# Kernel optimization log

Hardware: AMD Instinct MI355X
Metric: run time of the kernel (lower is better)

Reference implementation:

```python
"""Hybrid chunk-causal streaming encoder trunk, DEPTH layers, final RMSNorm.

Input  x: (BATCH, SEQ, D_MODEL) float32.  Output: (BATCH, SEQ, D_MODEL).
Even layers: parallel head groups of multi-head latent attention (MLA, low-rank
q / kv compression + decoupled rotary key, block-causal chunk mask) and
stick-breaking attention (no softmax, no positions, strictly causal), sharing one
combined input projection and one output projection (outputs concatenated).
Odd layers: chunked band attention (own chunk + 8 previous chunks) with a learned
per-head bias indexed by clipped relative distance.
Every layer: pre-RMSNorm -> mixer -> residual add, pre-RMSNorm -> SwiGLU -> residual add.
"""
import functools
import jax, jax.numpy as jnp
from jax import lax

D_MODEL = 1024
BATCH = 8
SEQ = 2048
DEPTH = 2

CHUNK = 64
Q_BLOCK = 128
MLA_HEADS = 8
MLA_NOPE = 64
MLA_ROPE = 32
MLA_V = 64
Q_LORA = 384
KV_LORA = 256
ROPE_THETA = 10000.0
SB_HEADS = 8
SB_DIM = 64
C_HEADS = 16
C_DIM = 64
LEFT_CHUNKS = 8
BAND = (LEFT_CHUNKS + 1) * CHUNK
REL_CLIP = 256
D_FF = -(-8 * D_MODEL // (3 * 256)) * 256
EVEN_IN = Q_LORA + KV_LORA + MLA_ROPE + 3 * SB_HEADS * SB_DIM
MIX_EVEN = MLA_HEADS * MLA_V + SB_HEADS * SB_DIM
MIX_ODD = C_HEADS * C_DIM
N_EVEN = (DEPTH + 1) // 2
N_ODD = DEPTH // 2
RMS_EPS = 1e-6


def rms_norm(x, g):
    x32 = x.astype(jnp.float32)
    y = x32 * lax.rsqrt(jnp.mean(x32 * x32, axis=-1, keepdims=True) + RMS_EPS)
    return (y * g.astype(jnp.float32)).astype(x.dtype)


def rope_tables(seq, dim):
    pos = jnp.arange(seq, dtype=jnp.float32)
    inv_freq = ROPE_THETA ** (-jnp.arange(0, dim, 2, dtype=jnp.float32) / dim)
    ang = pos[:, None] * inv_freq[None, :]
    return jnp.cos(ang), jnp.sin(ang)


def apply_rope(x, cos, sin):
    half = x.shape[-1] // 2
    c, s = cos.astype(x.dtype), sin.astype(x.dtype)
    x1, x2 = x[..., :half], x[..., half:]
    return jnp.concatenate([x1 * c - x2 * s, x2 * c + x1 * s], axis=-1)


def swiglu(u, w_gate, w_up, w_down):
    return (jax.nn.silu(u @ w_gate) * (u @ w_up)) @ w_down


def mla_stick_breaking_mixer(u, w_in, g_cq, w_uq, g_ckv, w_ukv, w_out):
    """Parallel head groups: MLA (8 heads) | stick-breaking (8 heads). u: (B,S,D)."""
    bsz, seq, _ = u.shape
    proj = u @ w_in
    o1 = Q_LORA
    o2 = o1 + KV_LORA
    o3 = o2 + MLA_ROPE
    nb = SB_HEADS * SB_DIM
    c_q, c_kv, k_r = proj[..., :o1], proj[..., o1:o2], proj[..., o2:o3]
    q_b = proj[..., o3:o3 + nb].reshape(bsz, seq, SB_HEADS, SB_DIM)
    k_b = proj[..., o3 + nb:o3 + 2 * nb].reshape(bsz, seq, SB_HEADS, SB_DIM)
    v_b = proj[..., o3 + 2 * nb:].reshape(bsz, seq, SB_HEADS, SB_DIM)

    cos, sin = rope_tables(seq, MLA_ROPE)
    q_a = (rms_norm(c_q, g_cq) @ w_uq).reshape(bsz, seq, MLA_HEADS, MLA_NOPE + MLA_ROPE)
    q_a = jnp.concatenate([q_a[..., :MLA_NOPE],
                           apply_rope(q_a[..., MLA_NOPE:], cos[:, None, :], sin[:, None, :])], axis=-1)
    kv = (rms_norm(c_kv, g_ckv) @ w_ukv).reshape(bsz, seq, MLA_HEADS, MLA_NOPE + MLA_V)
    k_rope = apply_rope(k_r, cos, sin)
    k_a = jnp.concatenate([kv[..., :MLA_NOPE],
                           jnp.broadcast_to(k_rope[:, :, None, :], (bsz, seq, MLA_HEADS, MLA_ROPE))], axis=-1)
    v_a = kv[..., MLA_NOPE:]
    scale_a = (MLA_NOPE + MLA_ROPE) ** -0.5
    scale_b = SB_DIM ** -0.5

    outs_a, outs_b = [], []
    for blk in range(seq // Q_BLOCK):
        t0 = blk * Q_BLOCK
        kend = t0 + Q_BLOCK
        t_pos = t0 + jnp.arange(Q_BLOCK)[:, None]
        s_pos = jnp.arange(kend)[None, :]
        s_a = jnp.einsum('bqhd,bkhd->bhqk', q_a[:, t0:kend], k_a[:, :kend]).astype(jnp.float32) * scale_a
        chunk_ok = (s_pos // CHUNK) <= (t_pos // CHUNK)
        p_a = jax.nn.softmax(jnp.where(chunk_ok, s_a, -jnp.inf), axis=-1)
        outs_a.append(jnp.einsum('bhqk,bkhd->bqhd', p_a.astype(v_a.dtype), v_a[:, :kend]))
        z = jnp.einsum('bqhd,bkhd->bhqk', q_b[:, t0:kend], k_b[:, :kend]).astype(jnp.float32) * scale_b
        before = s_pos < t_pos
        log_keep = jnp.where(before, jax.nn.log_sigmoid(-z), 0.0)
        log_between = lax.cumsum(log_keep, axis=3, reverse=True) - log_keep
        w_b = jnp.where(before, jnp.exp(jax.nn.log_sigmoid(z) + log_between), 0.0)
        outs_b.append(jnp.einsum('bhqk,bkhd->bqhd', w_b.astype(v_b.dtype), v_b[:, :kend]))

    o_a = jnp.concatenate(outs_a, axis=1).reshape(bsz, seq, MLA_HEADS * MLA_V)
    o_b = jnp.concatenate(outs_b, axis=1).reshape(bsz, seq, SB_HEADS * SB_DIM)
    return jnp.concatenate([o_a, o_b], axis=-1) @ w_out


def chunk_band_mixer(u, w_qkv, rel_bias, w_out):
    """Each chunk attends to itself and the previous LEFT_CHUNKS chunks. u: (B,S,D)."""
    bsz, seq, _ = u.shape
    n_chunks = seq // CHUNK
    qkv = (u @ w_qkv).reshape(bsz, n_chunks, CHUNK, 3, C_HEADS, C_DIM)
    q, k, v = qkv[:, :, :, 0], qkv[:, :, :, 1], qkv[:, :, :, 2]
    pad = ((0, 0), (LEFT_CHUNKS, 0), (0, 0), (0, 0), (0, 0))
    k_p = jnp.pad(k, pad)
    v_p = jnp.pad(v, pad)
    scores = jnp.concatenate(
        [jnp.einsum('bnqhd,bnkhd->bnhqk', q, k_p[:, i:i + n_chunks]) for i in range(LEFT_CHUNKS + 1)],
        axis=-1).astype(jnp.float32) * (C_DIM ** -0.5)
    q_in = jnp.arange(CHUNK)[:, None]
    j = jnp.arange(BAND)[None, :]
    rel = (LEFT_CHUNKS - j // CHUNK) * CHUNK + q_in - j % CHUNK
    bias = rel_bias[:, jnp.clip(rel, -REL_CLIP, REL_CLIP) + REL_CLIP]
    valid = (jnp.arange(n_chunks)[:, None] - LEFT_CHUNKS + j // CHUNK) >= 0
    scores = scores + bias.astype(jnp.float32)[None, None]
    p = jax.nn.softmax(jnp.where(valid[None, :, None, None, :], scores, -jnp.inf), axis=-1).astype(v.dtype)
    parts = [jnp.einsum('bnhqk,bnkhd->bnqhd', p[..., i * CHUNK:(i + 1) * CHUNK], v_p[:, i:i + n_chunks])
             for i in range(LEFT_CHUNKS + 1)]
    o = functools.reduce(jnp.add, parts)
    return o.reshape(bsz, seq, MIX_ODD) @ w_out


def setup_inputs(seed: int = 0) -> dict:
    key = jax.random.key(seed)
    ks = jax.random.split(key, 17)
    f32 = jnp.float32

    def nrm(k, shape, fan_in):
        return jax.random.normal(k, shape, f32) * (fan_in ** -0.5)

    def gain(k, shape):
        return 1.0 + 0.05 * jax.random.normal(k, shape, f32)

    return {
        "x": jax.random.normal(ks[0], (BATCH, SEQ, D_MODEL), f32),
        "ev_w_in": nrm(ks[1], (N_EVEN, D_MODEL, EVEN_IN), D_MODEL),
        "ev_g_cq": gain(ks[2], (N_EVEN, Q_LORA)),
        "ev_w_uq": nrm(ks[3], (N_EVEN, Q_LORA, MLA_HEADS * (MLA_NOPE + MLA_ROPE)), Q_LORA),
        "ev_g_ckv": gain(ks[4], (N_EVEN, KV_LORA)),
        "ev_w_ukv": nrm(ks[5], (N_EVEN, KV_LORA, MLA_HEADS * (MLA_NOPE + MLA_V)), KV_LORA),
        "ev_w_out": nrm(ks[6], (N_EVEN, MIX_EVEN, D_MODEL), MIX_EVEN),
        "od_w_qkv": nrm(ks[7], (N_ODD, D_MODEL, 3 * MIX_ODD), D_MODEL),
        "od_rel_bias": 0.1 * jax.random.normal(ks[8], (N_ODD, C_HEADS, 2 * REL_CLIP + 1), f32),
        "od_w_out": nrm(ks[9], (N_ODD, MIX_ODD, D_MODEL), MIX_ODD),
        "g_mix": gain(ks[10], (DEPTH, D_MODEL)),
        "g_ffn": gain(ks[11], (DEPTH, D_MODEL)),
        "w_gate": nrm(ks[12], (DEPTH, D_MODEL, D_FF), D_MODEL),
        "w_up": nrm(ks[13], (DEPTH, D_MODEL, D_FF), D_MODEL),
        "w_down": nrm(ks[14], (DEPTH, D_FF, D_MODEL), D_FF),
        "g_final": gain(ks[15], (D_MODEL,)),
    }


def reference(x, ev_w_in, ev_g_cq, ev_w_uq, ev_g_ckv, ev_w_ukv, ev_w_out,
              od_w_qkv, od_rel_bias, od_w_out, g_mix, g_ffn, w_gate, w_up, w_down, g_final):
    h = x
    for layer in range(DEPTH):
        u = rms_norm(h, g_mix[layer])
        if layer % 2 == 0:
            i = layer // 2
            h = h + mla_stick_breaking_mixer(u, ev_w_in[i], ev_g_cq[i], ev_w_uq[i],
                                             ev_g_ckv[i], ev_w_ukv[i], ev_w_out[i])
        else:
            i = layer // 2
            h = h + chunk_band_mixer(u, od_w_qkv[i], od_rel_bias[i], od_w_out[i])
        u = rms_norm(h, g_ffn[layer])
        h = h + swiglu(u, w_gate[layer], w_up[layer], w_down[layer])
    return rms_norm(h, g_final)
```

## Files before the change

kernel.hip:

```cpp
#include <hip/hip_runtime.h>
#include <hip/hip_cooperative_groups.h>
#include <cstdio>
#include <cstdint>
namespace cg = cooperative_groups;
#define REP_MLA 1
#define REP_SB 1
#define REP_BAND 1
#define REP_GU 1

#define LAS __attribute__((address_space(3)))
typedef unsigned short bf16_t;
typedef short bf16x8 __attribute__((ext_vector_type(8)));
typedef float f32x4 __attribute__((ext_vector_type(4)));
typedef float f32x2 __attribute__((ext_vector_type(2)));
typedef unsigned u32x4 __attribute__((ext_vector_type(4)));
typedef unsigned u32x2 __attribute__((ext_vector_type(2)));

constexpr int MTOK = 16384, SEQ = 2048, DM = 1024, DFF = 2816;
constexpr int NPROJ = 2208, NPROJ_P = 2304;
constexpr int C_CKV = 384, C_KR = 640, C_QB = 672, C_KB = 1184, C_VB = 1696;
constexpr int NQA = 768, NKVA = 1024, NQKV = 3072;
constexpr float RMS_EPS = 1e-6f;
constexpr float LOG2E = 1.4426950408889634f;
constexpr float QSCALE_A = 0.10206207261596577f * LOG2E;
constexpr float QSCALE_C = 0.125f * LOG2E;

constexpr size_t KiB = 1024, MiB = 1u << 20;
constexpr size_t WS_SSQ = 216 * MiB;
constexpr size_t WS_ROPE = 512 * KiB;
constexpr size_t WS_CTL = 768 * KiB, CTL_BYTES = 16 * KiB;
constexpr size_t WS_WIN = 1 * MiB;
constexpr size_t WS_WUQ = WS_WIN + (size_t)NPROJ_P * DM * 2;
constexpr size_t WS_WUKV = WS_WUQ + (size_t)NQA * 384 * 2;
constexpr size_t WS_WO0 = WS_WUKV + (size_t)NKVA * 256 * 2;
constexpr size_t WS_WGU0 = WS_WO0 + (size_t)DM * DM * 2;
constexpr size_t WS_WD0 = WS_WGU0 + (size_t)2 * DFF * DM * 2;
constexpr size_t WS_WQKV = WS_WD0 + (size_t)DM * DFF * 2;
constexpr size_t WS_WO1 = WS_WQKV + (size_t)NQKV * DM * 2;
constexpr size_t WS_WGU1 = WS_WO1 + (size_t)DM * DM * 2;
constexpr size_t WS_WD1 = WS_WGU1 + (size_t)2 * DFF * DM * 2;
constexpr size_t WS_WEND = WS_WD1 + (size_t)DM * DFF * 2;
constexpr size_t WS_HB = 50 * MiB;
constexpr size_t WS_A = 82 * MiB;
constexpr size_t WS_ATT = 178 * MiB;
constexpr size_t WS_SSQP = 210 * MiB;
constexpr size_t WS_END = 218 * MiB;
static_assert(WS_WEND <= WS_HB, "weights fit");
constexpr size_t OUT_QA = 0, OUT_KVA = 24 * MiB;

constexpr int NTHREADS = 512;
constexpr int LDS_BYTES = 147456;

__device__ __forceinline__ unsigned cvt_pk_bf16(float lo, float hi) { unsigned r; asm volatile("v_cvt_pk_bf16_f32 %0, %1, %2" : "=v"(r) : "v"(lo), "v"(hi)); return r; }
__device__ __forceinline__ float bflo(unsigned w) { return __uint_as_float(w << 16); }
__device__ __forceinline__ float bfhi(unsigned w) { return __uint_as_float(w & 0xffff0000u); }
__device__ __forceinline__ void unpack8(const u32x4 w, float* f) {
    f[0] = bflo(w.x); f[1] = bfhi(w.x); f[2] = bflo(w.y); f[3] = bfhi(w.y); f[4] = bflo(w.z); f[5] = bfhi(w.z); f[6] = bflo(w.w); f[7] = bfhi(w.w);
}
__device__ __forceinline__ float wave_sum(float v) {
#pragma unroll
    for (int o = 1; o < 64; o <<= 1) v += __shfl_xor(v, o);
    return v;
}
__device__ __forceinline__ float dot4(const f32x4 a) { return (a[0] * a[0] + a[1] * a[1]) + (a[2] * a[2] + a[3] * a[3]); }

struct Unit { int pm, pn; };
typedef unsigned long long u64;
__device__ __forceinline__ u64 ssq_fix(float s) { const unsigned hi = (unsigned)s; const unsigned lo = (unsigned)((s - (float)hi) * 4294967296.0f); return ((u64)hi << 32) | (u64)lo; }
__device__ __forceinline__ float ssq_get(const u64* p, int row) { const u64 v = p[row]; return (float)(unsigned)(v >> 32) + (float)(unsigned)v * 2.3283064365386963e-10f; }
__device__ __forceinline__ void ssq_add(u64* p, int row, float s) { atomicAdd(p + row, ssq_fix(s)); }


template <int MODE> struct EpiScale {
    static constexpr bool PERM = false, AFTER_DRAIN = false;
    bf16_t* O; int ldc; const u64* ssq_in; float inv_n; u64* ssq_a; u64* ssq_b; const f32x2* rope;
    __device__ __forceinline__ void operator()(const f32x4 (&acc)[2][2][4][2], const Unit& u, int wr, int wc, int fr, int fq) const {
        const int cb0 = u.pn * 256 + wc * 32;
#pragma unroll
        for (int ai = 0; ai < 2; ++ai)
#pragma unroll
            for (int m = 0; m < 4; ++m) {
                const int row = u.pm * 256 + ai * 128 + wr * 64 + m * 16 + fr;
                const float r = rsqrtf(ssq_get(ssq_in, row) * inv_n + RMS_EPS);
                const int pos = row & (SEQ - 1);
#pragma unroll
                for (int bj = 0; bj < 2; ++bj) {
                    const int cb = cb0 + 128 * bj;
                    float sc = r;
                    if (MODE == 1) sc *= QSCALE_A;
                    if (MODE == 3) { if (cb < 1024) sc *= QSCALE_C; }
                    f32x4 v0 = acc[ai][bj][m][0] * sc, v1 = acc[ai][bj][m][1] * sc;
                    bool ropeg = false;
                    if (MODE == 0) ropeg = (cb == C_KR);
                    if (MODE == 1) ropeg = ((cb % 96) == 64);
                    if (ropeg) {
#pragma unroll
                        for (int j = 0; j < 4; ++j) { const f32x2 cs = rope[pos * 16 + 4 * fq + j]; const float x1 = v0[j], x2 = v1[j]; v0[j] = x1 * cs.x - x2 * cs.y; v1[j] = x2 * cs.x + x1 * cs.y; }
                    }
                    if (MODE == 0) {
                        if (cb < C_KR) { float s = dot4(v0) + dot4(v1); s += __shfl_xor(s, 16); s += __shfl_xor(s, 32); if (fq == 0) ssq_add(cb < C_CKV ? ssq_a : ssq_b, row, s); }
                    }
                    bf16_t* p = O + (size_t)row * ldc + cb + 4 * fq;
                    u32x2 w0, w1; w0.x = cvt_pk_bf16(v0[0], v0[1]); w0.y = cvt_pk_bf16(v0[2], v0[3]); w1.x = cvt_pk_bf16(v1[0], v1[1]); w1.y = cvt_pk_bf16(v1[2], v1[3]);
                    *(u32x2*)p = w0; *(u32x2*)(p + 16) = w1;
                }
                asm volatile("" ::: "memory");
            }
    }
};

struct EpiResid {
    static constexpr bool PERM = false, AFTER_DRAIN = false;
    bf16_t* hb; u64* ssq;
    __device__ __forceinline__ void operator()(const f32x4 (&acc)[2][2][4][2], const Unit& u, int wr, int wc, int fr, int fq) const {
#pragma unroll
        for (int ai = 0; ai < 2; ++ai)
#pragma unroll
            for (int m = 0; m < 4; ++m) {
                const int row = u.pm * 256 + ai * 128 + wr * 64 + m * 16 + fr;
                float s = 0.f;
                u32x2 b[2][2];
#pragma unroll
                for (int bj = 0; bj < 2; ++bj)
#pragma unroll
                    for (int n = 0; n < 2; ++n) b[bj][n] = *(const u32x2*)(hb + (size_t)row * DM + u.pn * 256 + bj * 128 + wc * 32 + 16 * n + 4 * fq);
#pragma unroll
                for (int bj = 0; bj < 2; ++bj)
#pragma unroll
                    for (int n = 0; n < 2; ++n) {
                        const size_t off = (size_t)row * DM + u.pn * 256 + bj * 128 + wc * 32 + 16 * n + 4 * fq;
                        const f32x4 a = acc[ai][bj][m][n];
                        f32x4 h; h[0] = bflo(b[bj][n].x) + a[0]; h[1] = bfhi(b[bj][n].x) + a[1]; h[2] = bflo(b[bj][n].y) + a[2]; h[3] = bfhi(b[bj][n].y) + a[3];
                        u32x2 w; w.x = cvt_pk_bf16(h[0], h[1]); w.y = cvt_pk_bf16(h[2], h[3]); *(u32x2*)(hb + off) = w;
                        s += dot4(h);
                    }
                s += __shfl_xor(s, 16); s += __shfl_xor(s, 32);
                if (fq == 0) ssq_add(ssq, row, s);
                asm volatile("" ::: "memory");
            }
    }
};

struct EpiSwiglu {
    static constexpr bool PERM = true, AFTER_DRAIN = false;
    bf16_t* O; const u64* ssq_in;
    __device__ __forceinline__ void operator()(const f32x4 (&acc)[2][2][4][2], const Unit& u, int wr, int wc, int fr, int fq) const {
#pragma unroll
        for (int ai = 0; ai < 2; ++ai)
#pragma unroll
            for (int m = 0; m < 4; ++m) {
                const int row = u.pm * 256 + ai * 128 + wr * 64 + m * 16 + fr;
                const float r = rsqrtf(ssq_get(ssq_in, row) * (1.0f / DM) + RMS_EPS);
                float a[8];
#pragma unroll
                for (int n = 0; n < 2; ++n)
#pragma unroll
                    for (int j = 0; j < 4; ++j) { const float g = acc[ai][0][m][n][j] * r, uu = acc[ai][1][m][n][j] * r; a[4 * n + j] = g * __builtin_amdgcn_rcpf(1.0f + __expf(-g)) * uu; }
                u32x4 w; w.x = cvt_pk_bf16(a[0], a[1]); w.y = cvt_pk_bf16(a[2], a[3]); w.z = cvt_pk_bf16(a[4], a[5]); w.w = cvt_pk_bf16(a[6], a[7]);
                *(u32x4*)(O + (size_t)row * DFF + u.pn * 128 + wc * 32 + 8 * fq) = w;
                asm volatile("" ::: "memory");
            }
    }
};

__host__ __device__ __forceinline__ int perm32(int rho) { const int n = rho >> 4, i = rho & 15; return 8 * (i >> 2) + 4 * n + (i & 3); }
template <class Epi>
__device__ __forceinline__ void gemm_naive(const bf16_t* A, int lda, const bf16_t* Bt, int ldb, int nM, int nN, int K, const Epi& E) {
    constexpr bool PERM = Epi::PERM;
    const int tid = threadIdx.x, wid = tid >> 6, lane = tid & 63, wr = wid >> 2, wc = wid & 3, fr = lane & 15, fq = lane >> 4;
    for (int unit = blockIdx.x; unit < nM * nN; unit += gridDim.x) {
        Unit u; u.pm = unit / nN; u.pn = unit % nN;
        f32x4 acc[2][2][4][2];
#pragma unroll
        for (int a = 0; a < 2; ++a)
#pragma unroll
            for (int b = 0; b < 2; ++b)
#pragma unroll
                for (int m = 0; m < 4; ++m)
#pragma unroll
                    for (int n = 0; n < 2; ++n) acc[a][b][m][n] = (f32x4){0.f, 0.f, 0.f, 0.f};
        const bf16_t* Ab = A + (size_t)(u.pm * 256 + wr * 64 + fr) * lda + 8 * fq;
        const bf16_t* Bb = Bt + (size_t)(u.pn * 256 + wc * 32) * ldb + 8 * fq;
        const int br0 = PERM ? perm32(fr) : fr, br1 = PERM ? perm32(16 + fr) : 16 + fr;
        for (int k0 = 0; k0 < K; k0 += 32) {
            bf16x8 af[2][4], bq[2][2];
#pragma unroll
            for (int ai = 0; ai < 2; ++ai)
#pragma unroll
                for (int m = 0; m < 4; ++m) af[ai][m] = *(const bf16x8*)(Ab + (size_t)(ai * 128 + m * 16) * lda + k0);
#pragma unroll
            for (int bj = 0; bj < 2; ++bj) { bq[bj][0] = *(const bf16x8*)(Bb + (size_t)(bj * 128 + br0) * ldb + k0); bq[bj][1] = *(const bf16x8*)(Bb + (size_t)(bj * 128 + br1) * ldb + k0); }
#pragma unroll
            for (int ai = 0; ai < 2; ++ai)
#pragma unroll
                for (int bj = 0; bj < 2; ++bj)
#pragma unroll
                    for (int m = 0; m < 4; ++m)
#pragma unroll
                        for (int n = 0; n < 2; ++n) acc[ai][bj][m][n] = __builtin_amdgcn_mfma_f32_16x16x32_bf16(bq[bj][n], af[ai][m], acc[ai][bj][m][n], 0, 0, 0);
        }
        E(acc, u, wr, wc, fr, fq);
    }
}

#define PG8_LAS __attribute__((address_space(3)))
constexpr int BM = 256, BK = 64, HALF = 128, HTB = HALF * BK * 2  , STAGE_BYTES = 8 * HTB, NXCD = 8, WGM = 8;
__host__ __device__ __forceinline__ int lds_byte(int r, int c) { const int st = (r >> 4) * 2 + (c >> 5), rr = r & 15, cc = c & 31, ob = rr * 64 + cc * 2; return st * 1024 + (ob ^ (((ob >> 9) & 1) << 5)); }
__host__ __device__ __forceinline__ void stage_rc(int b, int& R, int& C) { const int st = b / 1024, sb = b % 1024, swz = sb ^ (((sb >> 9) & 1) << 5); R = (st >> 1) * 16 + swz / 64; C = (st & 1) * 32 + (swz % 64) / 2; }
struct Gemm { const bf16_t* A; const bf16_t* Bt; int M, N, K, lda, ldb; };
struct StaticOrder {
    int nM, nN, nwg, G, c;
    __host__ __device__ void init(int M, int N, int G_, int c_) { nM = M / BM; nN = N / BM; nwg = nM * nN; G = G_; c = c_; }
    __host__ __device__ bool next(int i, Unit& u) const {
// ... 78 lines not shown
            PG8_LDA(At, 1, 1); PG8_STAGE(PG8_SB(1, 0), b3, voffB); PG8_STAGE(PG8_SB(1, 1), b3 + hstepB, voffB); PG8_STAGE(PG8_SA(1, 0), a3, voffA);
            PG8_WAIT_V(8); PG8_WAIT_L(0); PG8_BAR; PG8_MMA(1, 0, At, B0); PG8_MMA(1, 1, At, B1); PG8_BAR; PG8_SCHED;
            } else {
            PG8_LDB(B0, 0, 0); PG8_SCHED; PG8_LDA(At, 0, 0); PG8_STAGE(PG8_SA(1, 1), a1 + hstepA, voffA);
            PG8_WAIT_L(8); PG8_BAR; PG8_WAIT_L(0); PG8_MMA(0, 0, At, B0); PG8_BAR; PG8_SCHED;
            PG8_LDB(B1, 0, 1); PG8_STAGE(PG8_SB(0, 0), b2, voffB);
            PG8_BAR; PG8_WAIT_L(0); PG8_MMA(0, 1, At, B1); PG8_BAR;
            PG8_LDA(At, 0, 1); PG8_STAGE(PG8_SA(0, 0), a2, voffA);
            PG8_BAR; PG8_WAIT_L(0); PG8_MMA(1, 0, At, B0); PG8_BAR; PG8_SCHED;
            PG8_STAGE(PG8_SB(0, 1), b2 + hstepB, voffB);
            PG8_WAIT_V(6); PG8_BAR; PG8_MMA(1, 1, At, B1); PG8_BAR;
            PG8_LDB(B0, 1, 0); PG8_SCHED; PG8_LDA(At, 1, 0); PG8_STAGE(PG8_SA(0, 1), a2 + hstepA, voffA);
            PG8_WAIT_L(8); PG8_BAR; PG8_WAIT_L(0); PG8_MMA(0, 0, At, B0); PG8_BAR; PG8_SCHED;
            PG8_LDB(B1, 1, 1); PG8_STAGE(PG8_SB(1, 0), b3, voffB);
            PG8_BAR; PG8_WAIT_L(0); PG8_MMA(0, 1, At, B1); PG8_BAR;
            PG8_LDA(At, 1, 1); PG8_STAGE(PG8_SA(1, 0), a3, voffA);
            PG8_BAR; PG8_WAIT_L(0); PG8_MMA(1, 0, At, B0); PG8_BAR; PG8_SCHED;
            PG8_STAGE(PG8_SB(1, 1), b3 + hstepB, voffB);
            PG8_WAIT_V(6); PG8_BAR; PG8_MMA(1, 1, At, B1); PG8_BAR;
            }
        }
        if constexpr (ALIGN_EPI) { if (wr == 0) PG8_BAR; }
        if constexpr (!Epi::AFTER_DRAIN) { E(acc, cur, wr, wc, fr, fq); S.done(cur); }
        if (!has_next) break;
#pragma unroll
        for (int a = 0; a < 2; ++a)
#pragma unroll
            for (int b = 0; b < 2; ++b)
#pragma unroll
                for (int m = 0; m < 4; ++m)
#pragma unroll
                    for (int n = 0; n < 2; ++n) acc[a][b][m][n] = (f32x4){0.f, 0.f, 0.f, 0.f};
        cur = nxt; cA = nA; cB = nB; ++ui;
        if constexpr (ALIGN_EPI) { if (wr == 1) PG8_BAR; }
    }
    PG8_WAIT_V(0);
    if constexpr (!ALIGN_EPI) { if (wr == 0) PG8_BAR; }
    PG8_BAR;
    if constexpr (Epi::AFTER_DRAIN) { E.fused(acc, cur, wr, wc, fr, fq, lds, wid, lane); S.done(cur); }
#undef PG8_SA
#undef PG8_SB
#undef PG8_STAGE
#undef PG8_LDA
#undef PG8_LDB
#undef PG8_MMA
#undef PG8_WAIT_V
#undef PG8_WAIT_L
#undef PG8_BAR
#undef PG8_SCHED
}
template <class Epi>
__device__ __forceinline__ void gemm_fast(LAS unsigned char* lds, const bf16_t* A, int lda, const bf16_t* Bt, int ldb, int M, int N, int K, const Epi& E) {
    Gemm g{A, Bt, M, N, K, lda, ldb}; StaticOrder S; S.init(M, N, (int)gridDim.x, (int)blockIdx.x);
    gemm_phase<Epi, StaticOrder, true, true>(lds, g, S, E);
}

__device__ __forceinline__ void p0_item(const float* W, int K, int N, const float* g, bf16_t* WT, int ldt, int mode, LAS float* scr, int item, int lane) {
    const int nblk = N / 32, kb = item / nblk, nb = item % nblk, k0 = 64 * kb, n0 = 32 * nb;
    { const int kr = lane >> 3, ch = lane & 7; f32x4 v[8];
#pragma unroll
      for (int i = 0; i < 8; ++i) v[i] = *(const f32x4*)(W + (size_t)(k0 + 8 * i + kr) * N + n0 + 4 * ch);
#pragma unroll
      for (int i = 0; i < 8; ++i) { const int kk = 8 * i + kr; const float gs = g ? g[k0 + kk] : 1.0f; LAS float* d = scr + kk * 33 + 4 * ch; d[0] = v[i][0] * gs; d[1] = v[i][1] * gs; d[2] = v[i][2] * gs; d[3] = v[i][3] * gs; } }
    asm volatile("s_waitcnt lgkmcnt(0)" ::: "memory");
    const int c = lane & 7;
#pragma unroll
    for (int j = 0; j < 4; ++j) {
        const int n = (lane >> 3) + 8 * j; const LAS float* s = scr + (8 * c) * 33 + n;
        u32x4 o; o.x = cvt_pk_bf16(s[0 * 33], s[1 * 33]); o.y = cvt_pk_bf16(s[2 * 33], s[3 * 33]); o.z = cvt_pk_bf16(s[4 * 33], s[5 * 33]); o.w = cvt_pk_bf16(s[6 * 33], s[7 * 33]);
        const int nn = n0 + n; const int row = (mode == 0) ? nn : ((nn >> 7) * 256 + (mode == 2 ? 128 : 0) + (nn & 127));
        *(u32x4*)(WT + (size_t)row * ldt + k0 + 8 * c) = o;
    }
    asm volatile("s_waitcnt lgkmcnt(0)" ::: "memory");
}


typedef float f32x16 __attribute__((ext_vector_type(16)));
constexpr int AT_VSTR = 72;
constexpr int AT_KBUF = 64 * 104 * 2, AT_VBUF = 64 * AT_VSTR * 2;
constexpr int AT_OFF_K = 0, AT_OFF_V = 2 * AT_KBUF, AT_OFF_BIAS = 2 * AT_KBUF + 2 * AT_VBUF, AT_OFF_FLAG = AT_OFF_BIAS + 2304;
__device__ __forceinline__ int crow16(int r, int hi) { return (r & 3) + 8 * (r >> 2) + 4 * hi; }
__device__ __forceinline__ int vperm(int key) { const int k16 = key & 15; return (key & ~15) + 8 * ((k16 >> 2) & 1) + 4 * (k16 >> 3) + (k16 & 3); }
__device__ __forceinline__ bf16x8 pack8(float a0, float a1, float a2, float a3, float a4, float a5, float a6, float a7) {
    u32x4 w; w.x = cvt_pk_bf16(a0, a1); w.y = cvt_pk_bf16(a2, a3); w.z = cvt_pk_bf16(a4, a5); w.w = cvt_pk_bf16(a6, a7); return __builtin_bit_cast(bf16x8, w);
}

template <int MODE>
__device__ __forceinline__ void attn_unit(LAS unsigned char* lds, int q0, const bf16_t* Qp, int ldq, const bf16_t* Kp, int ldk, const bf16_t* Krp, int ldkr, const bf16_t* Vp, int ldv, bf16_t* Op, const float* bias_g) {
    constexpr int DQK = (MODE == 0) ? 96 : 64, NDD = DQK / 16, KSTR = DQK + 8;
    int tid_ = threadIdx.x; asm volatile("" : "+v"(tid_));
    const int tid = tid_, lane = tid & 63, wid = __builtin_amdgcn_readfirstlane(tid >> 6), l31 = lane & 31, hi = lane >> 5;
    const int t0w = q0 + 32 * wid, trow = t0w + l31, nq = t0w >> 6;
    LAS float* biasl = (LAS float*)(lds + AT_OFF_BIAS);
    LAS int* flags = (LAS int*)(lds + AT_OFF_FLAG);
    if (MODE == 2) { for (int i = tid; i < 513; i += NTHREADS) biasl[i] = bias_g[i] * LOG2E; }
    bf16x8 qf[NDD];
#pragma unroll
    for (int dd = 0; dd < NDD; ++dd) qf[dd] = *(const bf16x8*)(Qp + (size_t)trow * ldq + 16 * dd + 8 * hi);
    f32x16 o0, o1;
#pragma unroll
    for (int r = 0; r < 16; ++r) { o0[r] = 0.f; o1[r] = 0.f; }
    float mrow = -1e30f, lrow = 0.f, carry = 0.f;
    const int kt_hi = (q0 + 255) >> 6;
    int kt_lo = 0; if (MODE == 2) { kt_lo = (q0 >> 6) - 8; if (kt_lo < 0) kt_lo = 0; }
    const int nt = kt_hi - kt_lo + 1;
    const int skey = tid >> 3, sch = tid & 7, rkey = tid >> 2, rch = tid & 3;
    const int vcol = vperm(lane);
    u32x4 kreg, krreg, vreg;
#define AT_KT(i) ((MODE == 1) ? (kt_hi - (i)) : (kt_lo + (i)))
#define AT_LOAD(kt) do { const size_t kb_ = (size_t)(kt) * 64; \
        kreg = *(const u32x4*)(Kp + (kb_ + skey) * ldk + sch * 8); \
        if (MODE == 0) { if (tid < 256) krreg = *(const u32x4*)(Krp + (kb_ + rkey) * ldkr + rch * 8); } \
        vreg = *(const u32x4*)(Vp + (kb_ + lane) * ldv + wid * 8); } while (0)
#define AT_STORE(bufi) do { LAS bf16_t* Ks_ = (LAS bf16_t*)(lds + AT_OFF_K + (bufi) * AT_KBUF); LAS bf16_t* Vt_ = (LAS bf16_t*)(lds + AT_OFF_V + (bufi) * AT_VBUF); \
        *(LAS u32x4*)(Ks_ + skey * KSTR + sch * 8) = kreg; \
        if (MODE == 0) { if (tid < 256) *(LAS u32x4*)(Ks_ + rkey * KSTR + 64 + rch * 8) = krreg; } \
        LAS bf16_t* vd_ = Vt_ + (wid * 8) * AT_VSTR + vcol; \
        vd_[0 * AT_VSTR] = (bf16_t)(vreg.x & 0xffffu); vd_[1 * AT_VSTR] = (bf16_t)(vreg.x >> 16); vd_[2 * AT_VSTR] = (bf16_t)(vreg.y & 0xffffu); vd_[3 * AT_VSTR] = (bf16_t)(vreg.y >> 16); \
        vd_[4 * AT_VSTR] = (bf16_t)(vreg.z & 0xffffu); vd_[5 * AT_VSTR] = (bf16_t)(vreg.z >> 16); vd_[6 * AT_VSTR] = (bf16_t)(vreg.w & 0xffffu); vd_[7 * AT_VSTR] = (bf16_t)(vreg.w >> 16); } while (0)
    AT_LOAD(AT_KT(0)); AT_STORE(0);
    __syncthreads();
    for (int i = 0; i < nt; ++i) {
        const int kt = AT_KT(i);
        if (i + 1 < nt) AT_LOAD(AT_KT(i + 1));
        bool part;
        if (MODE == 0) part = (kt <= nq);
        else if (MODE == 1) part = (64 * kt <= t0w + 30);
        else part = (kt <= nq) && (kt >= nq - 8);
        if (part) {
            const LAS bf16_t* Ks = (const LAS bf16_t*)(lds + AT_OFF_K + (i & 1) * AT_KBUF); const LAS bf16_t* Vt = (const LAS bf16_t*)(lds + AT_OFF_V + (i & 1) * AT_VBUF);
            f32x16 p0, p1;
#pragma unroll
            for (int r = 0; r < 16; ++r) { p0[r] = 0.f; p1[r] = 0.f; }
#pragma unroll
            for (int dd = 0; dd < NDD; ++dd) {
                const bf16x8 a0 = *(const LAS bf16x8*)(Ks + l31 * KSTR + 16 * dd + 8 * hi), a1 = *(const LAS bf16x8*)(Ks + (32 + l31) * KSTR + 16 * dd + 8 * hi);
                p0 = __builtin_amdgcn_mfma_f32_32x32x16_bf16(a0, qf[dd], p0, 0, 0, 0); p1 = __builtin_amdgcn_mfma_f32_32x32x16_bf16(a1, qf[dd], p1, 0, 0, 0);
            }
            if (MODE != 1) {
                if (MODE == 2) {
                    const int relb = trow - 64 * kt - 4 * hi;
#pragma unroll
                    for (int r = 0; r < 16; ++r) {
                        int rel0 = relb - ((r & 3) + 8 * (r >> 2)); int rel1 = rel0 - 32;
                        rel0 = rel0 > 256 ? 256 : (rel0 < -256 ? -256 : rel0); rel1 = rel1 > 256 ? 256 : (rel1 < -256 ? -256 : rel1);
                        p0[r] += biasl[256 + rel0]; p1[r] += biasl[256 + rel1];
                    }
                }
                float mx = fmaxf(p0[0], p1[0]);
#pragma unroll
                for (int r = 1; r < 16; ++r) mx = fmaxf(mx, fmaxf(p0[r], p1[r]));
                mx = fmaxf(mx, __shfl_xor(mx, 32));
                const float mnew = fmaxf(mrow, mx), alpha = __builtin_amdgcn_exp2f(mrow - mnew);
                mrow = mnew;
                float rs = 0.f;
#pragma unroll
                for (int r = 0; r < 16; ++r) { p0[r] = __builtin_amdgcn_exp2f(p0[r] - mnew); p1[r] = __builtin_amdgcn_exp2f(p1[r] - mnew); rs += p0[r] + p1[r]; }
                lrow = lrow * alpha + rs;
#pragma unroll
                for (int r = 0; r < 16; ++r) { o0[r] *= alpha; o1[r] *= alpha; }
            } else {
                const bool need_mask = (64 * kt + 63 >= t0w);
                const int kvb = 64 * kt + 4 * hi;
                float gs[8], lkq0[16], lkq1[16];
#pragma unroll
                for (int g = 0; g < 8; ++g) {
                    float s4 = 0.f;
#pragma unroll
                    for (int c = 0; c < 4; ++c) {
                        const int r = 4 * (g & 3) + c;
                        const float z2 = ((g < 4) ? p0[r] : p1[r]) * (0.125f * LOG2E);
                        const float sp2 = fmaxf(z2, 0.f) + __builtin_amdgcn_logf(1.0f + __builtin_amdgcn_exp2f(-fabsf(z2)));
                        const bool valid = !need_mask || (kvb + 8 * g + c < trow);
                        const float lk = valid ? -sp2 : 0.f;
                        const float ls = valid ? (z2 - sp2) : -1e30f;
                        if (g < 4) { p0[r] = ls; } else { p1[r] = ls; }
                        s4 += lk;
                        if (g < 4) { lkq0[r] = lk; } else { lkq1[r] = lk; }
                    }
                    gs[g] = s4;
                }
                float run = 0.f, after[8];
#pragma unroll
                for (int g = 7; g >= 0; --g) { const float pg = __shfl_xor(gs[g], 32); after[g] = run + (hi == 0 ? pg : 0.f); run += gs[g] + pg; }
#pragma unroll
                for (int g = 0; g < 8; ++g) {
                    float suf = carry + after[g];
#pragma unroll
                    for (int c = 3; c >= 0; --c) {
                        const int r = 4 * (g & 3) + c;
                        if (g < 4) { p0[r] = __builtin_amdgcn_exp2f(p0[r] + suf); suf += lkq0[r]; } else { p1[r] = __builtin_amdgcn_exp2f(p1[r] + suf); suf += lkq1[r]; }
                    }
                }
                carry += run;
            }
            const bf16x8 pb0 = pack8(p0[0], p0[1], p0[2], p0[3], p0[4], p0[5], p0[6], p0[7]), pb1 = pack8(p0[8], p0[9], p0[10], p0[11], p0[12], p0[13], p0[14], p0[15]);
            const bf16x8 pb2 = pack8(p1[0], p1[1], p1[2], p1[3], p1[4], p1[5], p1[6], p1[7]), pb3 = pack8(p1[8], p1[9], p1[10], p1[11], p1[12], p1[13], p1[14], p1[15]);
            const LAS bf16_t* v0p = Vt + l31 * AT_VSTR + 8 * hi; const LAS bf16_t* v1p = Vt + (32 + l31) * AT_VSTR + 8 * hi;
            o0 = __builtin_amdgcn_mfma_f32_32x32x16_bf16(*(const LAS bf16x8*)(v0p + 0), pb0, o0, 0, 0, 0);  o1 = __builtin_amdgcn_mfma_f32_32x32x16_bf16(*(const LAS bf16x8*)(v1p + 0), pb0, o1, 0, 0, 0);
            o0 = __builtin_amdgcn_mfma_f32_32x32x16_bf16(*(const LAS bf16x8*)(v0p + 16), pb1, o0, 0, 0, 0); o1 = __builtin_amdgcn_mfma_f32_32x32x16_bf16(*(const LAS bf16x8*)(v1p + 16), pb1, o1, 0, 0, 0);
            o0 = __builtin_amdgcn_mfma_f32_32x32x16_bf16(*(const LAS bf16x8*)(v0p + 32), pb2, o0, 0, 0, 0); o1 = __builtin_amdgcn_mfma_f32_32x32x16_bf16(*(const LAS bf16x8*)(v1p + 32), pb2, o1, 0, 0, 0);
            o0 = __builtin_amdgcn_mfma_f32_32x32x16_bf16(*(const LAS bf16x8*)(v0p + 48), pb3, o0, 0, 0, 0); o1 = __builtin_amdgcn_mfma_f32_32x32x16_bf16(*(const LAS bf16x8*)(v1p + 48), pb3, o1, 0, 0, 0);
        }
        if (i + 1 < nt) AT_STORE((i + 1) & 1);
        if (MODE == 1) { const int done = __all(carry < -151.0f) ? 1 : 0; if (lane == 0) flags[(i & 1) * 8 + wid] = done; }
        __syncthreads();
        if (MODE == 1) {
            int alld = 1;
#pragma unroll
            for (int w8 = 0; w8 < 8; ++w8) alld &= flags[(i & 1) * 8 + w8];
            if (alld) break;
        }
    }
// ... 257 lines not shown
#pragma unroll
            for (int j = 0; j < 4; ++j) { v[j] = xr[64 * j]; s += dot4(v[j]); }
            s = wave_sum(s);
            if (lane == 0) ssq[m] = ssq_fix(s);
#pragma unroll
            for (int j = 0; j < 4; ++j) { u32x2 w; w.x = cvt_pk_bf16(v[j][0], v[j][1]); w.y = cvt_pk_bf16(v[j][2], v[j][3]); *((u32x2*)(HB + (size_t)m * DM) + lane + 64 * j) = w; }
        }
    }
    GRID_SYNC();
    { EpiScale<0> E{PROJ, NPROJ_P, ssq, 1.0f / DM, ssq + MTOK, ssq + 2 * MTOK, rope}; GEMM(HB, DM, Win, DM, MTOK, NPROJ_P, DM, E); }
    CONV_TAIL(64, CV_R0, CV_R1);
    GRID_SYNC();
    { EpiScale<1> E{QA, NQA, ssq + MTOK, 1.0f / 384, nullptr, nullptr, rope}; GEMM(PROJ, NPROJ_P, Wuq, 384, MTOK, NQA, 384, E); }
    { EpiScale<2> E{KVA, NKVA, ssq + 2 * MTOK, 1.0f / 256, nullptr, nullptr, rope}; GEMM(PROJ + C_CKV, NPROJ_P, Wukv, 256, MTOK, NKVA, 256, E); }
    GRID_SYNC();
#ifdef NAIVE_ATTN
    attn_mla_naive(QA, KVA, PROJ, ATT);
    attn_sb_naive(PROJ, ATT);
#else
    for (int u = vcu; u < 256; u += G) {
        const int bh = u >> 2, j = u & 3, b = bh >> 3, h = bh & 7;
        const size_t rb = (size_t)b * SEQ;
        for (int k = 0; k < 2 * REP_MLA; ++k) { const int qt = (k & 1) ? 7 - j : j;
            attn_unit<0>(ldsp, 256 * qt, QA + rb * NQA + h * 96, NQA, KVA + rb * NKVA + h * 128, NKVA, PROJ + rb * NPROJ_P + C_KR, NPROJ_P, KVA + rb * NKVA + h * 128 + 64, NKVA, ATT + rb * DM + h * 64, nullptr); }
        for (int k = 0; k < 2 * REP_SB; ++k) { const int qt = (k & 1) ? 7 - j : j;
            attn_unit<1>(ldsp, 256 * qt, PROJ + rb * NPROJ_P + C_QB + h * 64, NPROJ_P, PROJ + rb * NPROJ_P + C_KB + h * 64, NPROJ_P, nullptr, 0, PROJ + rb * NPROJ_P + C_VB + h * 64, NPROJ_P, ATT + rb * DM + 512 + h * 64, nullptr); }
    }
#endif
    GRID_SYNC();
    { EpiResid E{HB, ssq + 3 * MTOK}; GEMM(ATT, DM, Wo0, DM, MTOK, DM, DM, E); }
    GRID_SYNC();
    for (int rep = 0; rep < REP_GU; ++rep) { EpiSwiglu E{ACT, ssq + 3 * MTOK}; GEMM(HB, DM, Wgu0, DM, MTOK, 2 * DFF, DM, E); }
    CONV_TAIL(128, CV_R1, CV_NITEMS);
    GRID_SYNC();
    { EpiResid E{HB, ssq + 4 * MTOK}; GEMM(ACT, DFF, Wd0, DFF, MTOK, DM, DFF, E); }
    GRID_SYNC();
    { EpiScale<3> E{QKV, NQKV, ssq + 4 * MTOK, 1.0f / DM, nullptr, nullptr, rope}; GEMM(HB, DM, Wqkv, DM, MTOK, NQKV, DM, E); }
    GRID_SYNC();
#ifdef NAIVE_ATTN
    attn_band_naive(QKV, args.in[8], ATT);
#else
    for (int u = vcu; u < 256; u += G) {
        const int bh = u >> 1, half = u & 1, b = bh >> 4, h = bh & 15;
        const size_t rb = (size_t)b * SEQ;
        for (int k = 0; k < 4 * REP_BAND; ++k)
            attn_unit<2>(ldsp, 256 * (4 * half + (k & 3)), QKV + rb * NQKV + h * 64, NQKV, QKV + rb * NQKV + 1024 + h * 64, NQKV, nullptr, 0, QKV + rb * NQKV + 2048 + h * 64, NQKV, ATT + rb * DM + h * 64, args.in[8] + h * 513);
    }
#endif
    GRID_SYNC();
    { EpiResid E{HB, ssq + 5 * MTOK}; GEMM(ATT, DM, Wo1, DM, MTOK, DM, DM, E); }
    GRID_SYNC();
    { EpiSwiglu E{ACT, ssq + 5 * MTOK}; GEMM(HB, DM, Wgu1, DM, MTOK, 2 * DFF, DM, E); }
    GRID_SYNC();
    { EpiResid E{HB, ssq + 6 * MTOK}; GEMM(ACT, DFF, Wd1, DFF, MTOK, DM, DFF, E); }
    GRID_SYNC();
    {
        const int tid = threadIdx.x, lane = tid & 63, wave = __builtin_amdgcn_readfirstlane(tid >> 6); (void)tid;
        const int gw = blockIdx.x * 8 + wave, NGW = G * 8;
        const f32x4* gf = (const f32x4*)args.in[15] + lane;
        for (int m = gw; m < MTOK; m += NGW) {
            const float r = rsqrtf(ssq_get(ssq + 6 * MTOK, m) * (1.0f / DM) + RMS_EPS);
            f32x4* p = (f32x4*)(out + (size_t)m * DM) + lane; const u32x2* hp = (const u32x2*)(HB + (size_t)m * DM) + lane;
#pragma unroll
            for (int j = 0; j < 4; ++j) { const u32x2 hv = hp[64 * j]; const f32x4 g4 = gf[64 * j]; f32x4 o; o[0] = bflo(hv.x) * r * g4[0]; o[1] = bfhi(hv.x) * r * g4[1]; o[2] = bflo(hv.y) * r * g4[2]; o[3] = bfhi(hv.y) * r * g4[3]; p[64 * j] = o; }
        }
    }
}

extern "C" void kernel_launch(void* const* d_in, const int* in_sizes, int n_in, void* d_out, int out_size, void* d_ws, size_t ws_size, hipStream_t stream) {
    static int grid = 0;
    if (grid == 0) {
        int dev = 0, cus = 0, per_cu = 0;
        hipGetDevice(&dev);
        hipDeviceGetAttribute(&cus, hipDeviceAttributeMultiprocessorCount, dev);
        hipFuncSetAttribute((const void*)fwd_megakernel, hipFuncAttributeMaxDynamicSharedMemorySize, LDS_BYTES);
        hipOccupancyMaxActiveBlocksPerMultiprocessor(&per_cu, (const void*)fwd_megakernel, NTHREADS, LDS_BYTES);
        if (per_cu < 1) per_cu = 1;
        if (per_cu > 1) per_cu = 1;
        grid = cus * per_cu;
        if (n_in != 16 || out_size != MTOK * DM || ws_size < WS_END) { fprintf(stderr, "kernel_launch: unexpected shapes n_in %d out %d ws %zu\n", n_in, out_size, ws_size); }
    }
    Args a{};
    for (int i = 0; i < 16; ++i) a.in[i] = (const float*)d_in[i];
    a.out = (float*)d_out; a.ws = (unsigned char*)d_ws;
    hipMemsetAsync((char*)d_ws + WS_CTL, 0, CTL_BYTES, stream);
    void* kargs[] = {&a};
    hipError_t e = hipLaunchCooperativeKernel((const void*)fwd_megakernel, dim3(grid), dim3(NTHREADS), kargs, LDS_BYTES, stream);
    if (e != hipSuccess) fprintf(stderr, "cooperative launch failed: %s (grid %d)\n", hipGetErrorString(e), grid);
}
```

Measured before the change: 1.117 ms.

## Fuse final RMSNorm into down-proj epilogue, lazy softmax rescale, hoist epilogue loads

When the grid has 256 blocks, the last down-projection GEMM gets a new epilogue. It adds the residual and accumulates the row sum of squares, then waits on a per-row-panel counter for the four column tiles. After that it applies the final RMSNorm and writes fp32 output directly, which removes a grid sync and a separate normalization pass. The attention softmax now rescales lazily: it only updates its reference max when a tile's max exceeds a threshold. It also uses v_max3, a constant bias for far chunks, and folds the max subtraction into the accumulator initialization. Epilogue loads of ssq and residual values are hoisted ahead of their use, and some compiler memory barriers are dropped; the spin-wait adds a risk of deadlock or timeout if blocks are not co-resident.

```diff
diff --git a/kernel.hip b/kernel.hip
--- a/kernel.hip
+++ b/kernel.hip
@@ -28,7 +28,7 @@
 constexpr size_t KiB = 1024, MiB = 1u << 20;
 constexpr size_t WS_SSQ = 216 * MiB;
 constexpr size_t WS_ROPE = 512 * KiB;
-constexpr size_t WS_CTL = 768 * KiB, CTL_BYTES = 16 * KiB;
+constexpr size_t WS_CTL = 768 * KiB, CTL_BYTES = 32 * KiB; constexpr int CW_PANEL = 4096;
 constexpr size_t WS_WIN = 1 * MiB;
 constexpr size_t WS_WUQ = WS_WIN + (size_t)NPROJ_P * DM * 2;
 constexpr size_t WS_WUKV = WS_WUQ + (size_t)NQA * 384 * 2;
@@ -67,7 +67,8 @@
 struct Unit { int pm, pn; };
 typedef unsigned long long u64;
 __device__ __forceinline__ u64 ssq_fix(float s) { const unsigned hi = (unsigned)s; const unsigned lo = (unsigned)((s - (float)hi) * 4294967296.0f); return ((u64)hi << 32) | (u64)lo; }
-__device__ __forceinline__ float ssq_get(const u64* p, int row) { const u64 v = p[row]; return (float)(unsigned)(v >> 32) + (float)(unsigned)v * 2.3283064365386963e-10f; }
+__device__ __forceinline__ float ssq_val(const u64 v) { return (float)(unsigned)(v >> 32) + (float)(unsigned)v * 2.3283064365386963e-10f; }
+__device__ __forceinline__ float ssq_get(const u64* p, int row) { return ssq_val(p[row]); }
 __device__ __forceinline__ void ssq_add(u64* p, int row, float s) { atomicAdd(p + row, ssq_fix(s)); }
 
 
@@ -76,12 +77,17 @@
     bf16_t* O; int ldc; const u64* ssq_in; float inv_n; u64* ssq_a; u64* ssq_b; const f32x2* rope;
     __device__ __forceinline__ void operator()(const f32x4 (&acc)[2][2][4][2], const Unit& u, int wr, int wc, int fr, int fq) const {
         const int cb0 = u.pn * 256 + wc * 32;
+        u64 sv[2][4];
+#pragma unroll
+        for (int ai = 0; ai < 2; ++ai)
+#pragma unroll
+            for (int m = 0; m < 4; ++m) sv[ai][m] = ssq_in[u.pm * 256 + ai * 128 + wr * 64 + m * 16 + fr];
 #pragma unroll
         for (int ai = 0; ai < 2; ++ai)
 #pragma unroll
             for (int m = 0; m < 4; ++m) {
                 const int row = u.pm * 256 + ai * 128 + wr * 64 + m * 16 + fr;
-                const float r = rsqrtf(ssq_get(ssq_in, row) * inv_n + RMS_EPS);
+                const float r = rsqrtf(ssq_val(sv[ai][m]) * inv_n + RMS_EPS);
                 const int pos = row & (SEQ - 1);
 #pragma unroll
                 for (int bj = 0; bj < 2; ++bj) {
@@ -104,7 +110,6 @@
                     u32x2 w0, w1; w0.x = cvt_pk_bf16(v0[0], v0[1]); w0.y = cvt_pk_bf16(v0[2], v0[3]); w1.x = cvt_pk_bf16(v1[0], v1[1]); w1.y = cvt_pk_bf16(v1[2], v1[3]);
                     *(u32x2*)p = w0; *(u32x2*)(p + 16) = w1;
                 }
-                asm volatile("" ::: "memory");
             }
     }
 };
@@ -114,30 +119,33 @@
     bf16_t* hb; u64* ssq;
     __device__ __forceinline__ void operator()(const f32x4 (&acc)[2][2][4][2], const Unit& u, int wr, int wc, int fr, int fq) const {
 #pragma unroll
-        for (int ai = 0; ai < 2; ++ai)
+        for (int ai = 0; ai < 2; ++ai) {
+            u32x2 b[4][2][2];
+#pragma unroll
+            for (int m = 0; m < 4; ++m)
+#pragma unroll
+                for (int bj = 0; bj < 2; ++bj)
+#pragma unroll
+                    for (int n = 0; n < 2; ++n) b[m][bj][n] = *(const u32x2*)(hb + (size_t)(u.pm * 256 + ai * 128 + wr * 64 + m * 16 + fr) * DM + u.pn * 256 + bj * 128 + wc * 32 + 16 * n + 4 * fq);
 #pragma unroll
             for (int m = 0; m < 4; ++m) {
                 const int row = u.pm * 256 + ai * 128 + wr * 64 + m * 16 + fr;
                 float s = 0.f;
-                u32x2 b[2][2];
-#pragma unroll
-                for (int bj = 0; bj < 2; ++bj)
-#pragma unroll
-                    for (int n = 0; n < 2; ++n) b[bj][n] = *(const u32x2*)(hb + (size_t)row * DM + u.pn * 256 + bj * 128 + wc * 32 + 16 * n + 4 * fq);
 #pragma unroll
                 for (int bj = 0; bj < 2; ++bj)
 #pragma unroll
                     for (int n = 0; n < 2; ++n) {
                         const size_t off = (size_t)row * DM + u.pn * 256 + bj * 128 + wc * 32 + 16 * n + 4 * fq;
-                        const f32x4 a = acc[ai][bj][m][n];
-                        f32x4 h; h[0] = bflo(b[bj][n].x) + a[0]; h[1] = bfhi(b[bj][n].x) + a[1]; h[2] = bflo(b[bj][n].y) + a[2]; h[3] = bfhi(b[bj][n].y) + a[3];
+                        const f32x4 a = acc[ai][bj][m][n]; const u32x2 bb = b[m][bj][n];
+                        f32x4 h; h[0] = bflo(bb.x) + a[0]; h[1] = bfhi(bb.x) + a[1]; h[2] = bflo(bb.y) + a[2]; h[3] = bfhi(bb.y) + a[3];
                         u32x2 w; w.x = cvt_pk_bf16(h[0], h[1]); w.y = cvt_pk_bf16(h[2], h[3]); *(u32x2*)(hb + off) = w;
                         s += dot4(h);
                     }
                 s += __shfl_xor(s, 16); s += __shfl_xor(s, 32);
                 if (fq == 0) ssq_add(ssq, row, s);
-                asm volatile("" ::: "memory");
             }
+            asm volatile("" ::: "memory");
+        }
     }
 };
 
@@ -145,12 +153,17 @@
     static constexpr bool PERM = true, AFTER_DRAIN = false;
     bf16_t* O; const u64* ssq_in;
     __device__ __forceinline__ void operator()(const f32x4 (&acc)[2][2][4][2], const Unit& u, int wr, int wc, int fr, int fq) const {
+        u64 sv[2][4];
+#pragma unroll
+        for (int ai = 0; ai < 2; ++ai)
+#pragma unroll
+            for (int m = 0; m < 4; ++m) sv[ai][m] = ssq_in[u.pm * 256 + ai * 128 + wr * 64 + m * 16 + fr];
 #pragma unroll
         for (int ai = 0; ai < 2; ++ai)
 #pragma unroll
             for (int m = 0; m < 4; ++m) {
                 const int row = u.pm * 256 + ai * 128 + wr * 64 + m * 16 + fr;
-                const float r = rsqrtf(ssq_get(ssq_in, row) * (1.0f / DM) + RMS_EPS);
+                const float r = rsqrtf(ssq_val(sv[ai][m]) * (1.0f / DM) + RMS_EPS);
                 float a[8];
 #pragma unroll
                 for (int n = 0; n < 2; ++n)
@@ -158,7 +171,72 @@
                     for (int j = 0; j < 4; ++j) { const float g = acc[ai][0][m][n][j] * r, uu = acc[ai][1][m][n][j] * r; a[4 * n + j] = g * __builtin_amdgcn_rcpf(1.0f + __expf(-g)) * uu; }
                 u32x4 w; w.x = cvt_pk_bf16(a[0], a[1]); w.y = cvt_pk_bf16(a[2], a[3]); w.z = cvt_pk_bf16(a[4], a[5]); w.w = cvt_pk_bf16(a[6], a[7]);
                 *(u32x4*)(O + (size_t)row * DFF + u.pn * 128 + wc * 32 + 8 * fq) = w;
-                asm volatile("" ::: "memory");
+            }
+    }
+};
+
+struct EpiFinal {
+    static constexpr bool PERM = false, AFTER_DRAIN = true;
+    const bf16_t* hb; u64* ssq; unsigned* cnt; const float* gfin; float* out;
+    __device__ __forceinline__ void operator()(const f32x4 (&)[2][2][4][2], const Unit&, int, int, int, int) const {}
+    __device__ __forceinline__ void fused(f32x4 (&acc)[2][2][4][2], const Unit& u, int wr, int wc, int fr, int fq, LAS unsigned char*, int, int) const {
+#pragma unroll
+        for (int ai = 0; ai < 2; ++ai) {
+            u32x2 b[4][2][2];
+#pragma unroll
+            for (int m = 0; m < 4; ++m)
+#pragma unroll
+                for (int bj = 0; bj < 2; ++bj)
+#pragma unroll
+                    for (int n = 0; n < 2; ++n) b[m][bj][n] = *(const u32x2*)(hb + (size_t)(u.pm * 256 + ai * 128 + wr * 64 + m * 16 + fr) * DM + u.pn * 256 + bj * 128 + wc * 32 + 16 * n + 4 * fq);
+#pragma unroll
+            for (int m = 0; m < 4; ++m) {
+                const int row = u.pm * 256 + ai * 128 + wr * 64 + m * 16 + fr;
+                float s = 0.f;
+#pragma unroll
+                for (int bj = 0; bj < 2; ++bj)
+#pragma unroll
+                    for (int n = 0; n < 2; ++n) {
+                        const f32x4 a = acc[ai][bj][m][n]; const u32x2 bb = b[m][bj][n];
+                        f32x4 h; h[0] = bflo(bb.x) + a[0]; h[1] = bfhi(bb.x) + a[1]; h[2] = bflo(bb.y) + a[2]; h[3] = bfhi(bb.y) + a[3];
+                        acc[ai][bj][m][n] = h; s += dot4(h);
+                    }
+                s += __shfl_xor(s, 16); s += __shfl_xor(s, 32);
+                if (fq == 0) ssq_add(ssq, row, s);
+            }
+            asm volatile("" ::: "memory");
+        }
+        asm volatile("s_waitcnt vmcnt(0)" ::: "memory");
+        __syncthreads();
+        if (threadIdx.x == 0) {
+            unsigned* c = cnt + 16 * u.pm;
+            __hip_atomic_fetch_add(c, 1u, __ATOMIC_RELEASE, __HIP_MEMORY_SCOPE_AGENT);
+            unsigned sp = 0;
+            while (__hip_atomic_load(c, __ATOMIC_RELAXED, __HIP_MEMORY_SCOPE_AGENT) < 4u) { __builtin_amdgcn_s_sleep(1); if (++sp > (1u << 22)) break; }
+            __builtin_amdgcn_fence(__ATOMIC_ACQUIRE, "agent");
+            asm volatile("s_waitcnt vmcnt(0)" ::: "memory");
+        }
+        __syncthreads();
+        u64 sv[2][4];
+#pragma unroll
+        for (int ai = 0; ai < 2; ++ai)
+#pragma unroll
+            for (int m = 0; m < 4; ++m) sv[ai][m] = __hip_atomic_load(ssq + (u.pm * 256 + ai * 128 + wr * 64 + m * 16 + fr), __ATOMIC_RELAXED, __HIP_MEMORY_SCOPE_AGENT);
+        f32x4 g4[2][2];
+#pragma unroll
+        for (int bj = 0; bj < 2; ++bj)
+#pragma unroll
+            for (int n = 0; n < 2; ++n) g4[bj][n] = *(const f32x4*)(gfin + u.pn * 256 + bj * 128 + wc * 32 + 16 * n + 4 * fq);
+#pragma unroll
+        for (int ai = 0; ai < 2; ++ai)
+#pragma unroll
+            for (int m = 0; m < 4; ++m) {
+                const int row = u.pm * 256 + ai * 128 + wr * 64 + m * 16 + fr;
+                const float r = rsqrtf(ssq_val(sv[ai][m]) * (1.0f / DM) + RMS_EPS);
+#pragma unroll
+                for (int bj = 0; bj < 2; ++bj)
+#pragma unroll
+                    for (int n = 0; n < 2; ++n) *(f32x4*)(out + (size_t)row * DM + u.pn * 256 + bj * 128 + wc * 32 + 16 * n + 4 * fq) = acc[ai][bj][m][n] * r * g4[bj][n];
             }
     }
 };
@@ -343,7 +421,7 @@
 template <class Epi>
 __device__ __forceinline__ void gemm_fast(LAS unsigned char* lds, const bf16_t* A, int lda, const bf16_t* Bt, int ldb, int M, int N, int K, const Epi& E) {
     Gemm g{A, Bt, M, N, K, lda, ldb}; StaticOrder S; S.init(M, N, (int)gridDim.x, (int)blockIdx.x);
-    gemm_phase<Epi, StaticOrder, true, true>(lds, g, S, E);
+    gemm_phase<Epi, StaticOrder, !Epi::AFTER_DRAIN, true>(lds, g, S, E);
 }
 
 __device__ __forceinline__ void p0_item(const float* W, int K, int N, const float* g, bf16_t* WT, int ldt, int mode, LAS float* scr, int item, int lane) {
@@ -376,6 +454,7 @@
     u32x4 w; w.x = cvt_pk_bf16(a0, a1); w.y = cvt_pk_bf16(a2, a3); w.z = cvt_pk_bf16(a4, a5); w.w = cvt_pk_bf16(a6, a7); return __builtin_bit_cast(bf16x8, w);
 }
 
+__device__ __forceinline__ float max3f(float a, float b, float c) { float r; asm("v_max3_f32 %0, %1, %2, %3" : "=v"(r) : "v"(a), "v"(b), "v"(c)); return r; }
 template <int MODE>
 __device__ __forceinline__ void attn_unit(LAS unsigned char* lds, int q0, const bf16_t* Qp, int ldq, const bf16_t* Kp, int ldk, const bf16_t* Krp, int ldkr, const bf16_t* Vp, int ldv, bf16_t* Op, const float* bias_g) {
     constexpr int DQK = (MODE == 0) ? 96 : 64, NDD = DQK / 16, KSTR = DQK + 8;
@@ -391,7 +470,10 @@
     f32x16 o0, o1;
 #pragma unroll
     for (int r = 0; r < 16; ++r) { o0[r] = 0.f; o1[r] = 0.f; }
-    float mrow = -1e30f, lrow = 0.f, carry = 0.f;
+    float mref = 0.f, lrow = 0.f, carry = 0.f; bool first = true;
+    f32x16 negm;
+#pragma unroll
+    for (int r = 0; r < 16; ++r) negm[r] = 0.f;
     const int kt_hi = (q0 + 255) >> 6;
     int kt_lo = 0; if (MODE == 2) { kt_lo = (q0 >> 6) - 8; if (kt_lo < 0) kt_lo = 0; }
     const int nt = kt_hi - kt_lo + 1;
@@ -421,8 +503,10 @@
         if (part) {
             const LAS bf16_t* Ks = (const LAS bf16_t*)(lds + AT_OFF_K + (i & 1) * AT_KBUF); const LAS bf16_t* Vt = (const LAS bf16_t*)(lds + AT_OFF_V + (i & 1) * AT_VBUF);
             f32x16 p0, p1;
-#pragma unroll
-            for (int r = 0; r < 16; ++r) { p0[r] = 0.f; p1[r] = 0.f; }
+            if (MODE == 1) {
+#pragma unroll
+                for (int r = 0; r < 16; ++r) { p0[r] = 0.f; p1[r] = 0.f; }
+            } else { p0 = negm; p1 = negm; }
 #pragma unroll
             for (int dd = 0; dd < NDD; ++dd) {
                 const bf16x8 a0 = *(const LAS bf16x8*)(Ks + l31 * KSTR + 16 * dd + 8 * hi), a1 = *(const LAS bf16x8*)(Ks + (32 + l31) * KSTR + 16 * dd + 8 * hi);
@@ -430,26 +514,40 @@
             }
             if (MODE != 1) {
                 if (MODE == 2) {
-                    const int relb = trow - 64 * kt - 4 * hi;
-#pragma unroll
-                    for (int r = 0; r < 16; ++r) {
-                        int rel0 = relb - ((r & 3) + 8 * (r >> 2)); int rel1 = rel0 - 32;
-                        rel0 = rel0 > 256 ? 256 : (rel0 < -256 ? -256 : rel0); rel1 = rel1 > 256 ? 256 : (rel1 < -256 ? -256 : rel1);
-                        p0[r] += biasl[256 + rel0]; p1[r] += biasl[256 + rel1];
+                    if (nq - kt >= 5) { const float cb = biasl[512];
+#pragma unroll
+                        for (int r = 0; r < 16; ++r) { p0[r] += cb; p1[r] += cb; }
+                    } else {
+                        const int relb = trow - 64 * kt - 4 * hi;
+#pragma unroll
+                        for (int r = 0; r < 16; ++r) {
+                            int rel0 = relb - ((r & 3) + 8 * (r >> 2)); int rel1 = rel0 - 32;
+                            rel0 = rel0 > 256 ? 256 : rel0; rel1 = rel1 > 256 ? 256 : rel1;
+                            p0[r] += biasl[256 + rel0]; p1[r] += biasl[256 + rel1];
+                        }
                     }
                 }
-                float mx = fmaxf(p0[0], p1[0]);
-#pragma unroll
-                for (int r = 1; r < 16; ++r) mx = fmaxf(mx, fmaxf(p0[r], p1[r]));
+                float mx = max3f(p0[0], p1[0], p0[1]);
+#pragma unroll
+                for (int r = 1; r < 15; r += 2) { mx = max3f(mx, p1[r], p0[r + 1]); mx = max3f(mx, p1[r + 1], p0[(r + 2 > 15) ? 15 : (r + 2)]); }
+                mx = fmaxf(mx, p1[15]);
                 mx = fmaxf(mx, __shfl_xor(mx, 32));
-                const float mnew = fmaxf(mrow, mx), alpha = __builtin_amdgcn_exp2f(mrow - mnew);
-                mrow = mnew;
+                if (first || __any(mx > 8.0f)) {
+                    const float dl = first ? mx : fmaxf(mx, 0.f);
+                    mref += dl;
+#pragma unroll
+                    for (int r = 0; r < 16; ++r) { p0[r] -= dl; p1[r] -= dl; }
+                    if (!first) { const float f = __builtin_amdgcn_exp2f(-dl); lrow *= f;
+#pragma unroll
+                        for (int r = 0; r < 16; ++r) { o0[r] *= f; o1[r] *= f; } }
+#pragma unroll
+                    for (int r = 0; r < 16; ++r) negm[r] = -mref;
+                    first = false;
+                }
                 float rs = 0.f;
 #pragma unroll
-                for (int r = 0; r < 16; ++r) { p0[r] = __builtin_amdgcn_exp2f(p0[r] - mnew); p1[r] = __builtin_amdgcn_exp2f(p1[r] - mnew); rs += p0[r] + p1[r]; }
-                lrow = lrow * alpha + rs;
-#pragma unroll
-                for (int r = 0; r < 16; ++r) { o0[r] *= alpha; o1[r] *= alpha; }
+                for (int r = 0; r < 16; ++r) { p0[r] = __builtin_amdgcn_exp2f(p0[r]); p1[r] = __builtin_amdgcn_exp2f(p1[r]); rs += p0[r] + p1[r]; }
+                lrow += rs;
             } else {
                 const bool need_mask = (64 * kt + 63 >= t0w);
                 const int kvb = 64 * kt + 4 * hi;
@@ -813,6 +911,11 @@
     GRID_SYNC();
     { EpiSwiglu E{ACT, ssq + 5 * MTOK}; GEMM(HB, DM, Wgu1, DM, MTOK, 2 * DFF, DM, E); }
     GRID_SYNC();
+    if (G == 256) {
+        EpiFinal E{HB, ssq + 6 * MTOK, (unsigned*)(args.ws + WS_CTL) + CW_PANEL, args.in[15], out};
+        gemm_fast((LAS unsigned char*)lds, ACT, DFF, Wd1, DFF, MTOK, DM, DFF, E);
+        return;
+    }
     { EpiResid E{HB, ssq + 6 * MTOK}; GEMM(ACT, DFF, Wd1, DFF, MTOK, DM, DFF, E); }
     GRID_SYNC();
     {
```

New measurement: 1.089 ms. 1.03x faster.
